# Optimization experiments

Measured on AMD Instinct MI355X. Metric: run time of the kernel, lower is better.

## Reference

```python
"""Hybrid bidirectional encoder block (one layer), Hymba-style parallel head groups.

Layer (pre-RMSNorm, plain residual adds):
  x = x + 1/2 * SwiGLU_1(RMSNorm(x))                      # macaron half-step FFN (before mixing)
  h = RMSNorm(x); z = h @ W_in                            # ONE combined input projection
  z -> [c_q | c_kv | k_rope | u | v]
    group B (8 heads): multi-head latent attention (low-rank q / kv, decoupled shared rotary key),
                       bidirectional, 128-query blocks swept with lax.map
    group A (8 channel groups x 128): chunked gMLP spatial gating u * (W_s v + b), chunks of 128
                       positions, full (unmasked) 128x128 position-mixing matrix per group
  x = x + W_out @ concat[RMSNorm(o_B), RMSNorm(o_A)]       # ONE output projection
  x = x + 1/2 * SwiGLU_2(RMSNorm(x))                      # macaron half-step FFN (after mixing)
Final RMSNorm.

Inputs:  x_prompt (BATCH, SEQ, D_MODEL), x_sample (DEC_BATCH, DEC_SEQ, D_MODEL), weights.
Outputs: (y_prompt (BATCH, SEQ, D_MODEL), y_sample (DEC_BATCH, DEC_SEQ, D_MODEL)).
"""
import math
import jax, jax.numpy as jnp
from jax import lax

D_MODEL = 2048
BATCH = 1
SEQ = 8192
DEPTH = 1
DEC_BATCH = 16
DEC_SEQ = 2048

MIX_WIDTH = D_MODEL
MLA_HEADS = 8
MLA_V_DIM = 128
MLA_NOPE_DIM = 128
MLA_ROPE_DIM = 64
Q_LORA = 512
KV_LORA = 512
MLA_WIDTH = MLA_HEADS * MLA_V_DIM
GMLP_GROUPS = 8
GMLP_GROUP_DIM = 128
GMLP_WIDTH = GMLP_GROUPS * GMLP_GROUP_DIM
CHUNK = 128
IN_WIDTH = Q_LORA + KV_LORA + MLA_ROPE_DIM + 2 * GMLP_WIDTH
D_FF = 5632
Q_BLOCK = 128
ROPE_THETA = 10000.0
EPS = 1e-6


def rms_norm(x, g):
    xf = x.astype(jnp.float32)
    y = xf * lax.rsqrt(jnp.mean(xf * xf, axis=-1, keepdims=True) + EPS)
    return (y * g.astype(jnp.float32)).astype(x.dtype)


def swiglu(h, w_gate, w_up, w_down):
    return (jax.nn.silu(h @ w_gate) * (h @ w_up)) @ w_down


def rope_tables(seq):
    inv = 1.0 / (ROPE_THETA ** (jnp.arange(0, MLA_ROPE_DIM, 2, dtype=jnp.float32) / MLA_ROPE_DIM))
    ang = jnp.arange(seq, dtype=jnp.float32)[:, None] * inv[None, :]
    return jnp.cos(ang), jnp.sin(ang)


def apply_rope(x, cos, sin):
    half = x.shape[-1] // 2
    x1 = x[..., :half].astype(jnp.float32)
    x2 = x[..., half:].astype(jnp.float32)
    out = jnp.concatenate([x1 * cos - x2 * sin, x1 * sin + x2 * cos], axis=-1)
    return out.astype(x.dtype)


def mla_attention(q_nope, q_rope, k_nope, k_rope, v):
    B, S, H, _ = q_nope.shape
    nblk = S // Q_BLOCK
    scale = 1.0 / math.sqrt(MLA_NOPE_DIM + MLA_ROPE_DIM)
    qn = jnp.moveaxis(q_nope.reshape(B, nblk, Q_BLOCK, H, MLA_NOPE_DIM), 1, 0)
    qr = jnp.moveaxis(q_rope.reshape(B, nblk, Q_BLOCK, H, MLA_ROPE_DIM), 1, 0)

    def block(args):
        qn_b, qr_b = args
        s = (jnp.einsum('bqhd,bkhd->bhqk', qn_b, k_nope, preferred_element_type=jnp.float32)
             + jnp.einsum('bqhd,bkd->bhqk', qr_b, k_rope, preferred_element_type=jnp.float32))
        p = jax.nn.softmax(s * scale, axis=-1).astype(v.dtype)
        return jnp.einsum('bhqk,bkhd->bqhd', p, v)

    o = lax.map(block, (qn, qr))
    return jnp.moveaxis(o, 0, 1).reshape(B, S, H * MLA_V_DIM)


def chunked_spatial_gating(u, v, g_v, w_s, b_s):
    B, S, _ = u.shape
    n = S // CHUNK
    vn = rms_norm(v.reshape(B, S, GMLP_GROUPS, GMLP_GROUP_DIM),
                  g_v.reshape(GMLP_GROUPS, GMLP_GROUP_DIM))
    vn = vn.reshape(B, n, CHUNK, GMLP_GROUPS, GMLP_GROUP_DIM)
    s = jnp.einsum('gij,bnjgc->bnigc', w_s, vn) + jnp.transpose(b_s)[None, None, :, :, None]
    return u * s.reshape(B, S, GMLP_WIDTH)


def encoder_layer(x, g_ffn1, w1_gate, w1_up, w1_down, g_mix, w_in, g_q, w_q_b, g_kv, w_kv_b,
                  g_v, w_s, b_s, g_out_attn, g_out_gmlp, w_out, g_ffn2, w2_gate, w2_up, w2_down):
    B, S, _ = x.shape
    x = x + 0.5 * swiglu(rms_norm(x, g_ffn1), w1_gate, w1_up, w1_down)

    z = rms_norm(x, g_mix) @ w_in
    o1 = Q_LORA
    o2 = o1 + KV_LORA
    o3 = o2 + MLA_ROPE_DIM
    o4 = o3 + GMLP_WIDTH
    c_q, c_kv, k_rope, u, v = z[..., :o1], z[..., o1:o2], z[..., o2:o3], z[..., o3:o4], z[..., o4:]

    cos, sin = rope_tables(S)
    q = (rms_norm(c_q, g_q) @ w_q_b).reshape(B, S, MLA_HEADS, MLA_NOPE_DIM + MLA_ROPE_DIM)
    q_nope = q[..., :MLA_NOPE_DIM]
    q_rope = apply_rope(q[..., MLA_NOPE_DIM:], cos[None, :, None, :], sin[None, :, None, :])
    kv = (rms_norm(c_kv, g_kv) @ w_kv_b).reshape(B, S, MLA_HEADS, MLA_NOPE_DIM + MLA_V_DIM)
    k_nope = kv[..., :MLA_NOPE_DIM]
    v_att = kv[..., MLA_NOPE_DIM:]
    k_rope = apply_rope(k_rope, cos[None], sin[None])
    o_attn = mla_attention(q_nope, q_rope, k_nope, k_rope, v_att)

    o_gmlp = chunked_spatial_gating(jax.nn.gelu(u), jax.nn.gelu(v), g_v, w_s, b_s)

    o = jnp.concatenate([rms_norm(o_attn, g_out_attn), rms_norm(o_gmlp, g_out_gmlp)], axis=-1)
    x = x + o @ w_out

    x = x + 0.5 * swiglu(rms_norm(x, g_ffn2), w2_gate, w2_up, w2_down)
    return x


def setup_inputs(seed: int = 0) -> dict:
    key = jax.random.key(seed)
    ks = iter(jax.random.split(key, 32))
    f32 = jnp.float32

    def nrm(shape, fan_in):
        return jax.random.normal(next(ks), shape, f32) * (fan_in ** -0.5)

    def gain(shape):
        return 1.0 + 0.01 * jax.random.normal(next(ks), shape, f32)

    L = DEPTH
    H = MLA_HEADS
    return {
        "x_prompt": jax.random.normal(next(ks), (BATCH, SEQ, D_MODEL), f32),
        "x_sample": jax.random.normal(next(ks), (DEC_BATCH, DEC_SEQ, D_MODEL), f32),
        "g_ffn1": gain((L, D_MODEL)),
        "w1_gate": nrm((L, D_MODEL, D_FF), D_MODEL),
        "w1_up": nrm((L, D_MODEL, D_FF), D_MODEL),
        "w1_down": nrm((L, D_FF, D_MODEL), D_FF),
        "g_mix": gain((L, D_MODEL)),
        "w_in": nrm((L, D_MODEL, IN_WIDTH), D_MODEL),
        "g_q": gain((L, Q_LORA)),
        "w_q_b": nrm((L, Q_LORA, H * (MLA_NOPE_DIM + MLA_ROPE_DIM)), Q_LORA),
        "g_kv": gain((L, KV_LORA)),
        "w_kv_b": nrm((L, KV_LORA, H * (MLA_NOPE_DIM + MLA_V_DIM)), KV_LORA),
        "g_v": gain((L, GMLP_WIDTH)),
        "w_s": nrm((L, GMLP_GROUPS, CHUNK, CHUNK), CHUNK),
        "b_s": 1.0 + 0.01 * jax.random.normal(next(ks), (L, GMLP_GROUPS, CHUNK), f32),
        "g_out_attn": gain((L, MLA_WIDTH)),
        "g_out_gmlp": gain((L, GMLP_WIDTH)),
        "w_out": nrm((L, MIX_WIDTH, D_MODEL), MIX_WIDTH),
        "g_ffn2": gain((L, D_MODEL)),
        "w2_gate": nrm((L, D_MODEL, D_FF), D_MODEL),
        "w2_up": nrm((L, D_MODEL, D_FF), D_MODEL),
        "w2_down": nrm((L, D_FF, D_MODEL), D_FF),
        "g_final": gain((D_MODEL,)),
    }


def _trunk(x, g_ffn1, w1_gate, w1_up, w1_down, g_mix, w_in, g_q, w_q_b, g_kv, w_kv_b,
           g_v, w_s, b_s, g_out_attn, g_out_gmlp, w_out, g_ffn2, w2_gate, w2_up, w2_down, g_final):
    for l in range(DEPTH):
        x = encoder_layer(x, g_ffn1[l], w1_gate[l], w1_up[l], w1_down[l], g_mix[l], w_in[l],
                          g_q[l], w_q_b[l], g_kv[l], w_kv_b[l], g_v[l], w_s[l], b_s[l],
                          g_out_attn[l], g_out_gmlp[l], w_out[l], g_ffn2[l],
                          w2_gate[l], w2_up[l], w2_down[l])
    return rms_norm(x, g_final)


def reference(x_prompt, x_sample, g_ffn1, w1_gate, w1_up, w1_down, g_mix, w_in, g_q, w_q_b,
              g_kv, w_kv_b, g_v, w_s, b_s, g_out_attn, g_out_gmlp, w_out, g_ffn2,
              w2_gate, w2_up, w2_down, g_final):
    y_prompt = _trunk(x_prompt, g_ffn1, w1_gate, w1_up, w1_down, g_mix, w_in, g_q, w_q_b,
                      g_kv, w_kv_b, g_v, w_s, b_s, g_out_attn, g_out_gmlp, w_out, g_ffn2,
                      w2_gate, w2_up, w2_down, g_final)
    y_sample = _trunk(x_sample, g_ffn1, w1_gate, w1_up, w1_down, g_mix, w_in, g_q, w_q_b,
                      g_kv, w_kv_b, g_v, w_s, b_s, g_out_attn, g_out_gmlp, w_out, g_ffn2,
                      w2_gate, w2_up, w2_down, g_final)
    return (y_prompt, y_sample)
```

## Files before the change

kernel.hip:

```cpp
#include <hip/hip_runtime.h>
#include <hip/hip_cooperative_groups.h>
#include <cstdio>
#include <cstdint>
namespace cg = cooperative_groups;

#ifndef FP8_FFN1
#define FP8_FFN1 0
#endif
#ifndef FP8_FFN2
#define FP8_FFN2 1
#endif
constexpr float W8SCALE = 32.f;
#ifndef FP8_DOWN2
#define FP8_DOWN2 1
#endif
constexpr float ACT8SCALE = 8.f, W8MAX = 256.f;
#ifndef MK_ONE_LAUNCH
#define MK_ONE_LAUNCH 1
#endif

__device__ __forceinline__ int tid_of(int wv) { int l; asm volatile("v_mbcnt_lo_u32_b32 %0, -1, 0\n\tv_mbcnt_hi_u32_b32 %0, -1, %0" : "=v"(l)); return wv * 64 + l; }
template <int MASK> __device__ __forceinline__ float xor_get(float v) { return __int_as_float(__builtin_amdgcn_ds_swizzle(__float_as_int(v), 0x1F | (MASK << 10))); }
__device__ __forceinline__ float xor32_sum(float v) { auto rr = __builtin_amdgcn_permlane32_swap(__float_as_uint(v), __float_as_uint(v), false, false); return __uint_as_float(rr[0]) + __uint_as_float(rr[1]); }
namespace pg8 {
// ... 132 lines not shown
        f32x4 csv[2][2];
#pragma unroll
        for (int bj = 0; bj < 2; ++bj)
#pragma unroll
            for (int n = 0; n < 2; ++n) csv[bj][n] = HAS_CS ? *(const f32x4*)(cs + col0 + bj * HALF + n * 16) * (csmul * alpha) : (f32x4){alpha, alpha, alpha, alpha};
#pragma unroll
        for (int ai = 0; ai < 2; ++ai)
#pragma unroll
            for (int m = 0; m < 4; ++m) { const int row = row0 + ai * HALF + m * 16; const size_t off = (size_t)row * ldc + col0; float sq = 0.f;
#pragma unroll
                for (int bj = 0; bj < 2; ++bj)
#pragma unroll
                    for (int n = 0; n < 2; ++n) { const size_t p = off + bj * HALF + n * 16; f32x4 b;
                        if constexpr (BASE16) { const u32x2v wb = *(const u32x2v*)((const bf16_t*)base + p); b = (f32x4){__uint_as_float(wb.x << 16), __uint_as_float(wb.x & 0xffff0000u), __uint_as_float(wb.y << 16), __uint_as_float(wb.y & 0xffff0000u)}; }
                        else b = *(const f32x4*)((const float*)base + p);
                        const f32x4 v = b + acc[ai][bj][m][n] * csv[bj][n]; if constexpr (HAS_OUT) *(f32x4*)(out + p) = v;
                        if constexpr (HAS_XB) { u32x2v w; w.x = cvt_pk_bf16(v[0], v[1]); w.y = cvt_pk_bf16(v[2], v[3]); *(u32x2v*)(xb + p) = w; }
                        if constexpr (HAS_X8) { int w8 = __builtin_amdgcn_cvt_pk_fp8_f32(v[0], v[1], 0, false); w8 = __builtin_amdgcn_cvt_pk_fp8_f32(v[2], v[3], w8, true); *(int*)(x8 + p) = w8; }
                        sq += (v[0] * v[0] + v[1] * v[1]) + (v[2] * v[2] + v[3] * v[3]); }
                if constexpr (HAS_SS) { sq += xor_get<16>(sq); sq = xor32_sum(sq); if (fq == 0) ss_add(ss + row, sq); } }
    }
};

template <class Epi, class Sched, bool ALIGN_EPI = false, bool SP2 = false, int MODE = 0>
__device__ __forceinline__ void gemm_phase(PG8_LAS unsigned char* lds, const Gemm g, const Sched S, const Epi E, const int wv) {
    const int tid = tid_of(wv), wid = __builtin_amdgcn_readfirstlane(tid >> 6), lane = tid & 63, wr = wid >> 2, wc = wid & 3, fr = lane & 15, fq = lane >> 4;
    constexpr bool FP8 = MODE == 1, BYTE_ELEMS = MODE != 0; constexpr int ES = BYTE_ELEMS ? 1 : 2;
    const int K = g.K, nt = K * ES / 128;
    unsigned voffA[2], voffB[2];
#pragma unroll
    for (int i = 0; i < 2; ++i) { int R, C; stage_rc(tid * 16 + i * 8192, R, C); const int Rb = Epi::PERM ? ((R & ~31) + perm32(R & 31)) : R;
        voffA[i] = (unsigned)(R * g.lda * ES + C * 2); voffB[i] = (unsigned)(Rb * g.ldb * ES + C * 2); }
    const size_t roffA = (size_t)64 * g.lda * ES, roffB = (size_t)64 * g.ldb * ES;
    const size_t kstep = (size_t)(BK * 2);
    const size_t hstepA = (size_t)HALF * g.lda * ES, hstepB = (size_t)HALF * g.ldb * ES;
    const size_t tstepA = 2 * hstepA, tstepB = 2 * hstepB;
    const unsigned ldsw = (unsigned)wid * 1024u;
    const int aoff = lds_byte(wr * 64 + fr, fq * 8), boff = lds_byte(wc * 32 + fr, fq * 8);
#define PG8_SA(b, h) (((b) * 2 + (h)) * HTB)
#define PG8_SB(b, h) ((4 + (b) * 2 + (h)) * HTB)
#define PG8_STAGE(bufoff, gbase, voff) do { _Pragma("unroll") for (int _i = 0; _i < 2; ++_i) \
        __builtin_amdgcn_global_load_lds((const unsigned*)((const char*)(gbase) + (BYTE_ELEMS ? _i * r##voff + (v##voff)[0] : (v##voff)[_i])), (PG8_LAS unsigned*)(lds + (bufoff) + ldsw + _i * 8192), 16, 0, 0); } while (0)
#define PG8_LDA(dst, b, h) do { _Pragma("unroll") for (int m = 0; m < 4; ++m) _Pragma("unroll") for (int k = 0; k < 2; ++k) dst[m][k] = *(const PG8_LAS bf16x8*)(lds + PG8_SA(b, h) + aoff + m * 2048 + k * 1024); } while (0)
#define PG8_LDB(dst, b, h) do { _Pragma("unroll") for (int n = 0; n < 2; ++n) _Pragma("unroll") for (int k = 0; k < 2; ++k) dst[n][k] = *(const PG8_LAS bf16x8*)(lds + PG8_SB(b, h) + boff + n * 2048 + k * 1024); } while (0)
#define PG8_MMA(ai, bj, At, Bt) do { __builtin_amdgcn_s_setprio(1); if constexpr (FP8) { _Pragma("unroll") for (int m = 0; m < 4; ++m) _Pragma("unroll") for (int n = 0; n < 2; ++n) \
        acc[ai][bj][m][n] = __builtin_amdgcn_mfma_scale_f32_16x16x128_f8f6f4(cat8(Bt[n][0], Bt[n][1]), cat8(At[m][0], At[m][1]), acc[ai][bj][m][n], 0, 0, 0, 0, 0, 0); } \
      else if constexpr (MODE == 2) { _Pragma("unroll") for (int m = 0; m < 4; ++m) _Pragma("unroll") for (int n = 0; n < 2; ++n) _Pragma("unroll") for (int k = 0; k < 2; ++k) \
// ... 20 lines not shown
    S.a_ready(cur);
    if constexpr (SP2) {
        PG8_STAGE(PG8_SB(0, 0), cB, offB); PG8_STAGE(PG8_SB(0, 1), cB + hstepB, offB); PG8_STAGE(PG8_SA(0, 0), cA, offA); PG8_STAGE(PG8_SA(0, 1), cA + hstepA, offA);
        if (wr == 1) PG8_BAR;
        PG8_WAIT_V(2); PG8_BAR;
        PG8_STAGE(PG8_SB(1, 0), cB + kstep, offB); PG8_STAGE(PG8_SA(1, 0), cA + kstep, offA); PG8_STAGE(PG8_SB(1, 1), cB + hstepB + kstep, offB);
        PG8_WAIT_V(6); PG8_BAR;
    } else {
        PG8_STAGE(PG8_SB(0, 0), cB, offB); PG8_STAGE(PG8_SA(0, 0), cA, offA); PG8_STAGE(PG8_SB(0, 1), cB + hstepB, offB); PG8_STAGE(PG8_SA(0, 1), cA + hstepA, offA);
        if (wr == 1) PG8_BAR;
        PG8_WAIT_V(4); PG8_BAR;
        PG8_STAGE(PG8_SB(1, 0), cB + kstep, offB); PG8_STAGE(PG8_SA(1, 0), cA + kstep, offA); PG8_STAGE(PG8_SB(1, 1), cB + hstepB + kstep, offB);
        PG8_WAIT_V(6); PG8_BAR;
    }
    for (;;) {
        const bool has_next = S.next(ui + 1, nxt);
        const char* nA = has_next ? (const char*)g.A + (size_t)nxt.pm * tstepA : cA; const char* nB = has_next ? (const char*)g.Bt + (size_t)nxt.pn * tstepB : cB;
        for (int t = 0; t < nt; t += 2) {
            const bool last = (t == nt - 2);
            const char* a1 = cA + (size_t)(t + 1) * kstep;
            const char* a2 = last ? nA : cA + (size_t)(t + 2) * kstep; const char* b2 = last ? nB : cB + (size_t)(t + 2) * kstep;
            const char* a3 = a2 + kstep; const char* b3 = b2 + kstep;
            if (last && has_next) S.a_ready(nxt);
            if constexpr (SP2) {
            PG8_LDB(B0, 0, 0); PG8_LDB(B1, 0, 1); PG8_SCHED; PG8_LDA(At, 0, 0); PG8_STAGE(PG8_SA(1, 1), a1 + hstepA, offA);
            PG8_WAIT_V(8); PG8_WAIT_L(0); PG8_BAR; PG8_MMA(0, 0, At, B0); PG8_MMA(0, 1, At, B1); PG8_BAR; PG8_SCHED;
            PG8_LDA(At, 0, 1); PG8_STAGE(PG8_SB(0, 0), b2, offB); PG8_STAGE(PG8_SB(0, 1), b2 + hstepB, offB); PG8_STAGE(PG8_SA(0, 0), a2, offA);
            PG8_WAIT_V(8); PG8_WAIT_L(0); PG8_BAR; PG8_MMA(1, 0, At, B0); PG8_MMA(1, 1, At, B1); PG8_BAR; PG8_SCHED;
            PG8_LDB(B0, 1, 0); PG8_LDB(B1, 1, 1); PG8_SCHED; PG8_LDA(At, 1, 0); PG8_STAGE(PG8_SA(0, 1), a2 + hstepA, offA);
            PG8_WAIT_V(8); PG8_WAIT_L(0); PG8_BAR; PG8_MMA(0, 0, At, B0); PG8_MMA(0, 1, At, B1); PG8_BAR; PG8_SCHED;
            PG8_LDA(At, 1, 1); PG8_STAGE(PG8_SB(1, 0), b3, offB); PG8_STAGE(PG8_SB(1, 1), b3 + hstepB, offB); PG8_STAGE(PG8_SA(1, 0), a3, offA);
            PG8_WAIT_V(8); PG8_WAIT_L(0); PG8_BAR; PG8_MMA(1, 0, At, B0); PG8_MMA(1, 1, At, B1); PG8_BAR; PG8_SCHED;
            } else {
            PG8_LDB(B0, 0, 0); PG8_SCHED; PG8_LDA(At, 0, 0); PG8_STAGE(PG8_SA(1, 1), a1 + hstepA, offA);
            PG8_WAIT_L(8); PG8_BAR; PG8_WAIT_L(0); PG8_MMA(0, 0, At, B0); PG8_BAR; PG8_SCHED;
            PG8_LDB(B1, 0, 1); PG8_STAGE(PG8_SB(0, 0), b2, offB);
            PG8_BAR; PG8_WAIT_L(0); PG8_MMA(0, 1, At, B1); PG8_BAR;
            PG8_LDA(At, 0, 1); PG8_STAGE(PG8_SA(0, 0), a2, offA);
            PG8_BAR; PG8_WAIT_L(0); PG8_MMA(1, 0, At, B0); PG8_BAR; PG8_SCHED;
            PG8_STAGE(PG8_SB(0, 1), b2 + hstepB, offB);
            PG8_WAIT_V(6); PG8_BAR; PG8_MMA(1, 1, At, B1); PG8_BAR;
            PG8_LDB(B0, 1, 0); PG8_SCHED; PG8_LDA(At, 1, 0); PG8_STAGE(PG8_SA(0, 1), a2 + hstepA, offA);
            PG8_WAIT_L(8); PG8_BAR; PG8_WAIT_L(0); PG8_MMA(0, 0, At, B0); PG8_BAR; PG8_SCHED;
            PG8_LDB(B1, 1, 1); PG8_STAGE(PG8_SB(1, 0), b3, offB);
            PG8_BAR; PG8_WAIT_L(0); PG8_MMA(0, 1, At, B1); PG8_BAR;
            PG8_LDA(At, 1, 1); PG8_STAGE(PG8_SA(1, 0), a3, offA);
// ... 304 lines not shown
}
__device__ __forceinline__ int v_st(int k, int c) { const int kk = (k & ~0xC) | ((k & 4) << 1) | ((k & 8) >> 1); return ((kk >> 3) * 4 + (c >> 5)) * 512 + ((kk & 7) * 32 + (c & 31)) * 2; }
__device__ __forceinline__ int v_rd_base(int lane) { return ((lane & 3) << 3) | (((lane >> 2) & 3) << 6) | (((lane >> 4) & 1) << 5) | (((lane >> 5) & 1) << 8); }
constexpr int v_rd_off(int d0, int ks, int half) { return d0 * 512 + ks * 4096 + half * 2048; }
template <int OFF> __device__ __forceinline__ s16x4 tr_read(int vb) {
  s16x4 r; asm volatile("ds_read_b64_tr_b16 %0, %1 offset:%2" : "=&v"(r) : "v"(vb), "i"(OFF) : "memory"); return r;
}
template <int D0> __device__ __forceinline__ void pv_one(f32x16& od, int vb, bf16x8 pa0, bf16x8 pa1, bf16x8 pa2, bf16x8 pa3) {
  const s16x4 l0 = tr_read<v_rd_off(D0, 0, 0)>(vb), h0 = tr_read<v_rd_off(D0, 0, 1)>(vb), l1 = tr_read<v_rd_off(D0, 1, 0)>(vb), h1 = tr_read<v_rd_off(D0, 1, 1)>(vb);
  const s16x4 l2 = tr_read<v_rd_off(D0, 2, 0)>(vb), h2 = tr_read<v_rd_off(D0, 2, 1)>(vb), l3 = tr_read<v_rd_off(D0, 3, 0)>(vb), h3 = tr_read<v_rd_off(D0, 3, 1)>(vb);
  asm volatile("s_waitcnt lgkmcnt(0)" ::: "memory"); SBAR();
#define PK(L, H) (bf16x8){L[0], L[1], L[2], L[3], H[0], H[1], H[2], H[3]}
  od = __builtin_amdgcn_mfma_f32_32x32x16_bf16(pa0, PK(l0, h0), od, 0, 0, 0);
  od = __builtin_amdgcn_mfma_f32_32x32x16_bf16(pa1, PK(l1, h1), od, 0, 0, 0);
  od = __builtin_amdgcn_mfma_f32_32x32x16_bf16(pa2, PK(l2, h2), od, 0, 0, 0);
  od = __builtin_amdgcn_mfma_f32_32x32x16_bf16(pa3, PK(l3, h3), od, 0, 0, 0);
#undef PK
}
__device__ __forceinline__ void pv_d0(f32x16* o, int vb, bf16x8 pa0, bf16x8 pa1, bf16x8 pa2, bf16x8 pa3) {
  pv_one<0>(o[0], vb, pa0, pa1, pa2, pa3); pv_one<1>(o[1], vb, pa0, pa1, pa2, pa3); pv_one<2>(o[2], vb, pa0, pa1, pa2, pa3); pv_one<3>(o[3], vb, pa0, pa1, pa2, pa3);
}

__device__ __forceinline__ void attn_dense_body(const bf16* __restrict__ Qb, const bf16* __restrict__ Kn, const bf16* __restrict__ Kr, const bf16* __restrict__ Vh,
                                                bf16* __restrict__ Ob, int seq, char* lds, const int wv) {
  const int tid = tid_of(wv), wid = tid >> 6, lane = tid & 63, r32 = lane & 31, hi = lane >> 5;
  char* V_lds = lds + OFF_V; char* K_lds = lds + OFF_K; char* KR_lds = lds + OFF_KR;
  float* ws = (float*)(lds + OFF_WS) + wid * 64; float* li_l = ws; float* al_l = ws + 32;
  float m_reg = -1e30f, l_reg = 0; f32x16 o[4] = {}; bf16x8 qr[NQR]; char* ql = lds + OFF_QL + wid * (NQL * 1024) + lane * 16;
  const bf16* Qw = Qb + (long)(wid * QBLK + r32) * LDQ + hi * 8;
#pragma unroll
  for (int d0 = 0; d0 < 12; ++d0) { const bf16x8 t = *reinterpret_cast<const bf16x8*>(Qw + d0 * 16); if (d0 < NQR) qr[d0 < NQR ? d0 : 0] = t; else *reinterpret_cast<bf16x8*>(ql + (d0 - NQR) * 1024) = t; }
  const int sr = tid >> 4, sc = (tid & 15) * 8, vst0 = v_st(sr, sc), vst1 = v_st(32 + sr, sc);
  const int krr = tid >> 3, krc = (tid & 7) * 8;
  const int vb0 = (int)(uintptr_t)V_lds + v_rd_base(lane);
  struct { bf16x8 vs0, vs1, ks0, ks1, kr; } sr_[SDEPTH];
const unsigned offV0 = (unsigned)(sr * LDKV + sc) * 2u, offV1 = (unsigned)((32 + sr) * LDKV + sc) * 2u, offKR = (unsigned)(krr * LDKR + krc) * 2u;
#define SLOAD(i, k0) do { const char* vt_ = (const char*)Vh + (size_t)(k0) * (LDKV * 2); const char* kt_ = (const char*)Kn + (size_t)(k0) * (LDKV * 2); const char* rt_ = (const char*)Kr + (size_t)(k0) * (LDKR * 2); \
    sr_[i].vs0 = *reinterpret_cast<const bf16x8*>(vt_ + offV0); sr_[i].vs1 = *reinterpret_cast<const bf16x8*>(vt_ + offV1); \
    sr_[i].ks0 = *reinterpret_cast<const bf16x8*>(kt_ + offV0); sr_[i].ks1 = *reinterpret_cast<const bf16x8*>(kt_ + offV1); \
    sr_[i].kr = *reinterpret_cast<const bf16x8*>(rt_ + offKR); } while (0)
#define SWRITE(b, i) do { *(bf16x8*)(V_lds + (b) * SHM_V + vst0) = sr_[i].vs0;          \
    *(bf16x8*)(V_lds + (b) * SHM_V + vst1) = sr_[i].vs1; int kc = sc * 2;               \
    *(bf16x8*)(K_lds + (b) * SHM_K + KSWZ(sr, kc)) = sr_[i].ks0;                       \
    *(bf16x8*)(K_lds + (b) * SHM_K + KSWZ(32 + sr, kc)) = sr_[i].ks1;                  \
    *(bf16x8*)(KR_lds + (b) * SHM_KR + KRSWZ(krr, krc * 2)) = sr_[i].kr; } while (0)
#define SWAIT() do { if constexpr (SDEPTH == 2) asm volatile("s_waitcnt vmcnt(5)" ::: "memory"); else asm volatile("s_waitcnt vmcnt(0)" ::: "memory"); } while (0)
#define RESC(a) do { if (__any((a) < 1.f)) { if (hi == 0) al_l[r32] = (a); asm volatile("s_waitcnt lgkmcnt(0)" ::: "memory"); \
// ... 11 lines not shown
    pv_d0(o, vb0, pa0, pa1, pa2, pa3); partialSM(pB0, pB1, m_reg, mnB, alB);
    __syncthreads(); SWAIT(); SWRITE(0, SE);
    RESC(alB); __syncthreads();
    SBAR(); qkt(pA0, pA1, K_lds, KR_lds, qr, ql, r32, hi);
    finishSM(pB0, pB1, alB, l_reg, pa0, pa1, pa2, pa3); SBAR();
    if (SDEPTH == 1 || j + 3 < NT) SLOAD(SE, (j + 1 + SDEPTH) * KVBLK); SBAR();
    pv_d0(o, vb0 + SHM_V, pa0, pa1, pa2, pa3); partialSM(pA0, pA1, m_reg, mnA, alA);
    __syncthreads(); SWAIT(); SWRITE(1, SO);
    RESC(alA); __syncthreads();
  }
  SBAR(); qkt(pB0, pB1, K_lds + SHM_K, KR_lds + SHM_KR, qr, ql, r32, hi);
  finishSM(pA0, pA1, alA, l_reg, pa0, pa1, pa2, pa3); SBAR();
  pv_d0(o, vb0, pa0, pa1, pa2, pa3); partialSM(pB0, pB1, m_reg, mnB, alB);
  __syncthreads(); RESC(alB);
  finishSM(pB0, pB1, alB, l_reg, pa0, pa1, pa2, pa3); SBAR();
  pv_d0(o, vb0 + SHM_V, pa0, pa1, pa2, pa3);
  if (hi == 0) li_l[r32] = l_reg; asm volatile("s_waitcnt lgkmcnt(0)" ::: "memory");
  float rli[16];
#pragma unroll
  for (int r = 0; r < 16; ++r) rli[r] = __builtin_amdgcn_rcpf(li_l[crow(r, hi)]);
  bf16* Ow = Ob + (long)(wid * QBLK) * LDO;
#pragma unroll
  for (int r = 0; r < 16; ++r) { int orow = crow(r, hi);
#pragma unroll
    for (int d0 = 0; d0 < 4; ++d0) Ow[(long)orow * LDO + d0 * 32 + r32] = (bf16)(cvtpk(o[d0][r] * rli[r], 0.f) & 0xffffu); }
#undef SLOAD
#undef SWRITE
#undef SWAIT
#undef RESC
}
}

__device__ __forceinline__ void gmlp_unit(const bf16* Z, const bf16* Wsp, const float* b_s, const float* g_v, bf16* O, int chunk, int g, char* lds, const int wv) {
  const int tid = tid_of(wv), wid = tid >> 6, lane = tid & 63, r32 = lane & 31, hi = lane >> 5;
  constexpr int PITCH = 136;
  bf16* VT = (bf16*)lds;
  const bf16* Zc = Z + (size_t)chunk * 128 * ZW;
  bf16x8 af[8];
  { const bf16* Ar = Wsp + (size_t)g * 16384 + (size_t)((wid & 3) * 32 + r32) * 128 + hi * 8;
#pragma unroll
    for (int k = 0; k < 8; ++k) af[k] = *reinterpret_cast<const bf16x8*>(Ar + k * 16); }
  __syncthreads();
  {
    const int j = tid >> 2, cg = tid & 3; u32x4 w[4]; float sq = 0.f;
    const bf16* zr = Zc + (size_t)j * ZW + Z_V + g * 128 + cg * 8;
#pragma unroll
    for (int i = 0; i < 4; ++i) w[i] = *(const u32x4*)(zr + 32 * i);
#pragma unroll
    for (int i = 0; i < 4; ++i) { float f[8]; unpack8(w[i], f);
#pragma unroll
      for (int e = 0; e < 8; ++e) sq += f[e] * f[e]; }
    sq += xor_get<1>(sq); sq += xor_get<2>(sq);
    const float rs = __builtin_amdgcn_rsqf(sq * (1.f / 128.f) + EPS);
#pragma unroll
    for (int i = 0; i < 4; ++i) { const int c0 = (cg + 4 * i) * 8; float f[8]; unpack8(w[i], f);
      const float* gp = g_v + g * 128 + c0; const f32x4 g0 = *(const f32x4*)gp, g1 = *(const f32x4*)(gp + 4);
      unsigned p0 = pk2(f[0] * rs * g0.x, f[1] * rs * g0.y), p1 = pk2(f[2] * rs * g0.z, f[3] * rs * g0.w), p2 = pk2(f[4] * rs * g1.x, f[5] * rs * g1.y), p3 = pk2(f[6] * rs * g1.z, f[7] * rs * g1.w);
      if (cg & 1) { const unsigned t = p0; p0 = p1; p1 = p2; p2 = p3; p3 = t; }
      if (cg & 2) { unsigned t = p0; p0 = p2; p2 = t; t = p1; p1 = p3; p3 = t; }
      const unsigned q[4] = {p0, p1, p2, p3};
#pragma unroll
      for (int d = 0; d < 4; ++d) { const int dd = (d + cg) & 3; VT[(c0 + 2 * dd) * PITCH + j] = (bf16)(q[d] & 0xffff); VT[(c0 + 2 * dd + 1) * PITCH + j] = (bf16)(q[d] >> 16); } }
  }
  __syncthreads();
  const int ib = (wid & 3) * 32, cb = (wid >> 2) * 64;
  f32x16 a0 = {}, a1 = {};
#pragma unroll
  for (int k = 0; k < 8; ++k) {
    const bf16x8 b0 = *reinterpret_cast<const bf16x8*>(VT + (cb + r32) * PITCH + k * 16 + hi * 8);
    const bf16x8 b1 = *reinterpret_cast<const bf16x8*>(VT + (cb + 32 + r32) * PITCH + k * 16 + hi * 8);
    a0 = __builtin_amdgcn_mfma_f32_32x32x16_bf16(b0, af[k], a0, 0, 0, 0);
    a1 = __builtin_amdgcn_mfma_f32_32x32x16_bf16(b1, af[k], a1, 0, 0, 0);
  }
  { const int i = ib + r32; const float bb = b_s[g * 128 + i]; const size_t row = (size_t)chunk * 128 + i;
    const bf16* up = Z + row * ZW + Z_U + g * 128 + cb + 4 * hi; bf16* op = O + row * DM + 1024 + g * 128 + cb + 4 * hi;
#pragma unroll
    for (int q = 0; q < 4; ++q) {
      const u32x2 w0 = *(const u32x2*)(up + 8 * q), w1 = *(const u32x2*)(up + 32 + 8 * q);
      u32x2 o0, o1;
      o0.x = pk2(bf_lo(w0.x) * (a0[4 * q + 0] + bb), bf_hi(w0.x) * (a0[4 * q + 1] + bb)); o0.y = pk2(bf_lo(w0.y) * (a0[4 * q + 2] + bb), bf_hi(w0.y) * (a0[4 * q + 3] + bb));
      o1.x = pk2(bf_lo(w1.x) * (a1[4 * q + 0] + bb), bf_hi(w1.x) * (a1[4 * q + 1] + bb)); o1.y = pk2(bf_lo(w1.y) * (a1[4 * q + 2] + bb), bf_hi(w1.y) * (a1[4 * q + 3] + bb));
      *(u32x2*)(op + 8 * q) = o0; *(u32x2*)(op + 32 + 8 * q) = o1; } }
}

#define XB_TMO      128
#define XB_XCNT(j)  (256  + 64 * (j))
#define XB_XSUB(j)  (1280 + 64 * (j))
#define XB_XGEN(j)  (2304 + 64 * (j))
#define XB_TOP      3328
#define XB_TOPGEN   3392
#define XCD_BAR_WORDS 3456
#define XB_SPIN_CAP (1u << 18)
__device__ __forceinline__ unsigned xb_ld(unsigned* p)              { return __hip_atomic_load(p, __ATOMIC_RELAXED, __HIP_MEMORY_SCOPE_AGENT); }
__device__ __forceinline__ unsigned xb_add(unsigned* p, unsigned v) { return __hip_atomic_fetch_add(p, v, __ATOMIC_RELAXED, __HIP_MEMORY_SCOPE_AGENT); }
__device__ __forceinline__ unsigned xb_xcc_id() { return (unsigned)__builtin_amdgcn_s_getreg((3 << 11) | 20) & 0xFu; }
#define XB_SPIN(cond, bar) do { unsigned _sp = 0; while (cond) { __builtin_amdgcn_s_sleep(1); \
    if ((++_sp & 255u) == 0u) { if (xb_ld(&(bar)[XB_TMO])) break; if (_sp > XB_SPIN_CAP) { atomicAdd(&(bar)[XB_TMO], 1u); break; } } } } while (0)
struct XcdBarrier { unsigned* bar; unsigned x; volatile LAS unsigned* st; };
__device__ __forceinline__ XcdBarrier xcd_barrier_post(unsigned* bar, volatile LAS unsigned* st) {
    XcdBarrier b; b.bar = bar; b.x = xb_xcc_id(); b.st = st;
    if (threadIdx.x == 0) (void)xb_add(&bar[XB_XCNT(b.x)], 1u);
    return b;
}
__device__ __forceinline__ void xcd_barrier_complete(unsigned* bar, unsigned x, unsigned& nloc, unsigned& nx) {
    const unsigned G = gridDim.x * gridDim.y * gridDim.z;
// ... 19 lines not shown
        const unsigned old = xb_add(&bar[XB_XSUB(b.x)], 1u);
        const unsigned gen = old / nloc;
        if (old + 1u == (gen + 1u) * nloc) {
            __builtin_amdgcn_fence(__ATOMIC_RELEASE, "agent");
            asm volatile("s_waitcnt vmcnt(0)" ::: "memory");
            const unsigned og = xb_add(&bar[XB_TOP], 1u);
            const unsigned tg = og / nx;
            if (og + 1u == (tg + 1u) * nx) xb_add(&bar[XB_TOPGEN], 1u);
            else XB_SPIN(xb_ld(&bar[XB_TOPGEN]) == tg, bar);
            __builtin_amdgcn_fence(__ATOMIC_ACQUIRE, "agent");
            xb_add(&bar[XB_XGEN(b.x)], 1u);
            asm volatile("s_waitcnt vmcnt(0)" ::: "memory");
        } else {
            XB_SPIN(xb_ld(&bar[XB_XGEN(b.x)]) == gen, bar);
            __builtin_amdgcn_fence(__ATOMIC_ACQUIRE, "agent");
            asm volatile("s_waitcnt vmcnt(0)" ::: "memory");
        }
    }
    __syncthreads();
}

struct Args { const float* in[23]; float* out; unsigned char* ws; int ph_lo, ph_hi; };

template <class Epi, int MODE = 0>
__device__ __forceinline__ void run_gemm(LAS unsigned char* lds, const void* A, int lda, const void* Bt, int ldb, int M, int N, int K, const Epi E, const int wv, int base = -1, int stride = 0, int cnt = 0x7fffffff) {
    pg8::Gemm g{A, Bt, M, N, K, lda, ldb}; pg8::StaticOrder S; S.init(M, N, (int)gridDim.x, (int)blockIdx.x);
    if (base >= 0) { S.base = base; S.stride = stride; } S.cnt = cnt;
    pg8::gemm_phase<Epi, pg8::StaticOrder, true, true, MODE>(lds, g, S, E, wv);
}

__global__ void __launch_bounds__(512) mk_fwd(Args args) {
    extern __shared__ __attribute__((aligned(16))) unsigned char lds_raw[];
    LAS unsigned char* lds = (LAS unsigned char*)lds_raw;
    const int G = gridDim.x;
    const int wv = __builtin_amdgcn_readfirstlane(threadIdx.x >> 6);
    volatile LAS unsigned* bar_st = (volatile LAS unsigned*)(lds + (LDS_BYTES - 64));
    if (threadIdx.x < 2) bar_st[threadIdx.x] = 0u;
    __syncthreads();
    unsigned* barw = (unsigned*)(args.ws);
    XcdBarrier xbar; xbar.bar = barw; xbar.x = 0; xbar.st = bar_st;
#define LANE_INIT const int tid = tid_of(wv), lane = tid & 63, wave = wv, gw = blockIdx.x * 8 + wave, NGW = G * 8; (void)tid; (void)lane; (void)gw; (void)NGW;
#define PH_WS unsigned char* ws = args.ws; float* X = args.out; (void)X; (void)ws;
#define x_p (args.in[0])
#define x_s (args.in[1])
#define g_ffn1 (args.in[2])
#define w1_gate (args.in[3])
#define w1_up (args.in[4])
#define w1_down (args.in[5])
#define g_mix (args.in[6])
#define w_in (args.in[7])
#define g_q (args.in[8])
// ... 17 lines not shown
#define W2U ((bf16*)(ws + WS_W2U))
#define W2D ((bf16*)(ws + WS_W2D))
#define WIN ((bf16*)(ws + WS_WIN))
#define WQ ((bf16*)(ws + WS_WQ))
#define WKV ((bf16*)(ws + WS_WKV))
#define WOUT ((bf16*)(ws + WS_WOUT))
#define WSP ((bf16*)(ws + WS_WSP))
#define H ((bf16*)(ws + WS_H))
#define ACT ((bf16*)(ws + WS_ACT))
#define Z ((bf16*)(ws + WS_Z))
#define Q ((bf16*)(ws + WS_Q))
#define KV ((bf16*)(ws + WS_KV))
#define H2 ((bf16*)(ws + WS_H2))
#define X1B ((bf16*)X)
#define X2B ((bf16*)X + (size_t)T * DM)
#define CM ((float*)(ws + WS_CM))
#define RS1 ((float*)(ws + WS_RS))
#define RS2 ((float*)(ws + WS_RS) + T)
#define SS ((pg8::u64*)(ws + WS_SS))
#define SS1 (SS)
#define SS3 (SS + T)
#define SSQ (SS + 2 * T)
#define SSKV (SS + 3 * T)
#define IN(k) true
#define SEAM(k) do { if ((k) == 0) { cg::this_grid().sync(); xbar = xcd_barrier_post(barw, bar_st); } else xcd_barrier(xbar, wv); } while (0)

    if (IN(0)) {
        PH_WS LANE_INIT
        LAS float* scr = (LAS float*)(lds + wave * 16640);
        constexpr int I_UP = (DM / 64) * (DFF / 64), I_DN = (DFF / 64) * (DM / 64), I_IN = (DM / 64) * (3136 / 64), I_Q = (512 / 64) * (QW / 64), I_KV = (512 / 64) * (KVW / 64), I_OUT = (DM / 64) * (DM / 64);
        constexpr int I_CM = 4 * (DFF / 64), I_CMD = 4 * (DM / 64); constexpr int NITEMS = 4 * I_CM + I_CMD + 2 * I_DN + I_IN + I_Q + I_KV + I_OUT;
        for (int it = gw; it < NITEMS; it += NGW) {
            int r = it;
            if (r < 4 * I_CM) {
                const int mat = r / I_CM, it2 = r % I_CM;
                p0_colmax_item(mat == 0 ? w1_gate : mat == 1 ? w1_up : mat == 2 ? w2_gate : w2_up, DM, DFF, CM + mat * DFF, it2, lane, mat >= 2 ? g_ffn2 : nullptr); continue; } r -= 4 * I_CM;
            if (r < I_CMD) { p0_colmax_item(w2_down, DFF, DM, CM + 4 * DFF, r, lane, nullptr); continue; } r -= I_CMD;
            if (r < I_DN) { p0_transpose_item(w1_down, DFF, DM, W1D, 0, scr, r, lane); continue; } r -= I_DN;
            if (r < I_DN) { if (!FP8_DOWN2) p0_transpose_item(w2_down, DFF, DM, W2D, 0, scr, r, lane); continue; } r -= I_DN;
            if (r < I_IN) { p0_transpose_item(w_in, DM, 3136, WIN, 3, scr, r, lane, g_mix); continue; } r -= I_IN;
            if (r < I_Q) { p0_transpose_item(w_q_b, 512, QW, WQ, 4, scr, r, lane, g_q); continue; } r -= I_Q;
            if (r < I_KV) { p0_transpose_item(w_kv_b, 512, KVW, WKV, 0, scr, r, lane, g_kv); continue; } r -= I_KV;
            p0_transpose_item(w_out, DM, DM, WOUT, 0, scr, r, lane);
        }
        const int gt = blockIdx.x * 512 + tid, NGT = G * 512;
        if (blockIdx.x == 0) for (int i = tid; i < XCD_BAR_WORDS; i += 512) barw[i] = 0u;
        for (int i = gt; i < 192 * DM / 8; i += NGT) ((u32x4*)(WIN + (size_t)1088 * DM))[i] = (u32x4){0u, 0u, 0u, 0u};
        for (int i = gt; i < 4 * T / 2; i += NGT) ((u32x4*)SS)[i] = (u32x4){0u, 0u, 0u, 0u};
        for (int i = gt; i < 8 * 128 * 128 / 2; i += NGT) ((unsigned*)WSP)[i] = pk2(w_s[2 * i], w_s[2 * i + 1]);
        for (int i = gt; i < 8192 * 32; i += NGT) { const int pos = i >> 5, k = i & 31; const double a = (double)pos * c_inv_rev[k]; const float fr = (float)(a - floor(a));
            rope[(size_t)pos * 64 + k] = __builtin_amdgcn_cosf(fr); rope[(size_t)pos * 64 + 32 + k] = __builtin_amdgcn_sinf(fr); }
        for (int m = gw; m < T; m += NGW) { const float* xr = (m < TP ? x_p + (size_t)m * DM : x_s + (size_t)(m - TP) * DM);
            rms_row_to_i8(xr, g_ffn1, (unsigned char*)H + (size_t)m * DM, RS1 + m, lane); }
    }
    SEAM(0);
    {
        PH_WS LANE_INIT
        LAS float* scr = (LAS float*)(lds + wave * 16640);
        constexpr int I_UP = (DM / 64) * (DFF / 64), I_DN8 = FP8_DOWN2 ? (DFF / 64) * (DM / 64) : 0;
        for (int it = gw; it < I_DN8; it += NGW) p0_transpose_item8(w2_down, DFF, DM, (unsigned char*)W2D, 0, scr, it, lane, nullptr, 1.f, CM + 4 * DFF);
        for (int it = gw; it < 4 * I_UP; it += NGW) { const int mat = it / I_UP, r = it % I_UP;
            p0_transpose_item_i8(mat == 0 ? w1_gate : mat == 1 ? w1_up : mat == 2 ? w2_gate : w2_up, DM, DFF, (unsigned char*)(mat < 2 ? W1U : W2U), 1 + (mat & 1), scr, r, lane, mat >= 2 ? g_ffn2 : nullptr, CM + mat * DFF); }
    }
    SEAM(20);
    if (IN(1)) { PH_WS pg8::EpiSwiGLU<false> E{ACT, DFF, RS1, CM, CM + DFF, 1.f / 127.f}; run_gemm<pg8::EpiSwiGLU<false>, 2>(lds, H, DM, W1U, DM, T, 2 * DFF, DM, E, wv); }
    SEAM(1);
    if (IN(2)) { PH_WS
        { pg8::EpiResid<true, false, 1, true, false, false, false> E{x_p, nullptr, DM, X1B, SS1, nullptr, nullptr, 1.f}; run_gemm(lds, ACT, DFF, W1D, DFF, TP, DM, DFF, E, wv); }
        { pg8::EpiResid<true, false, 1, true, false, false, false> E{x_s, nullptr, DM, X1B + (size_t)TP * DM, SS1 + TP, nullptr, nullptr, 1.f}; run_gemm(lds, ACT + (size_t)TP * DFF, DFF, W1D, DFF, TS, DM, DFF, E, wv); }
    }
    SEAM(2);
    const bool rebal = (G == 256);
    if (IN(3)) { PH_WS pg8::EpiZ E{Z, ZW, SS1, SSQ, SSKV, rope}; run_gemm(lds, X1B, DM, WIN, DM, T, ZW, DM, E, wv, -1, 0, rebal ? 8 : 0x7fffffff); }
    SEAM(3);
    if (IN(4)) { PH_WS
        const int c_ = (int)blockIdx.x;
        if (rebal && c_ < 32) { pg8::EpiZ E{Z, ZW, SS1, SSQ, SSKV, rope}; run_gemm(lds, X1B, DM, WIN, DM, T, ZW, DM, E, wv, 2048 + c_, 256, 1); }
        { pg8::EpiQRope E{Q, QW, rope, SSQ};
          if (!rebal) run_gemm(lds, Z, ZW, WQ, 512, T, QW, 512, E, wv);
          else if (c_ >= 32) run_gemm(lds, Z, ZW, WQ, 512, T, QW, 512, E, wv, c_ - 32, 224, 4);
          else run_gemm(lds, Z, ZW, WQ, 512, T, QW, 512, E, wv, 896 + c_, 32, 2); }
        { pg8::EpiBf16 E{KV, KVW, SSKV, 1.f / 512.f}; run_gemm(lds, Z + 512, ZW, WKV, 512, T, KVW, 512, E, wv); }
    }
    SEAM(4);
    if (IN(5)) { PH_WS
        const int c = blockIdx.x;
        for (int u = c; u < (T / 128) * 8; u += G) gmlp_unit(Z, WSP, b_s, g_v, H, u >> 3, u & 7, (char*)lds_raw, wv);
        for (int u = c; u < 256 + 1024; u += G) {
            int head, row0, krow0, seq;
            if (u < 256) { head = u & 7; row0 = (u >> 3) * 256; krow0 = 0; seq = TP; }
            else { const int v = u - 256; head = v & 7; const int idx = v >> 3; const int sq = idx >> 3, qb = idx & 7; krow0 = TP + sq * 2048; row0 = krow0 + qb * 256; seq = 2048; }
            __syncthreads();
            att::attn_dense_body(Q + (size_t)row0 * QW + head * 192, KV + (size_t)krow0 * KVW + head * 256, Z + (size_t)krow0 * ZW + Z_KR, KV + (size_t)krow0 * KVW + head * 256 + 128,
                                 H + (size_t)row0 * DM + head * 128, seq, (char*)lds_raw, wv);
        }
    }
    SEAM(5);
    if (IN(6)) { PH_WS LANE_INIT for (int m = gw; m < T; m += NGW) onorm_row(H + (size_t)m * DM, g_out_attn, g_out_gmlp, lane); }
    SEAM(6);
    if (IN(7)) { PH_WS pg8::EpiResid<true, false, 2, false, false, true, false> E{X1B, nullptr, DM, X2B, nullptr, nullptr, nullptr, 1.f}; run_gemm(lds, H, DM, WOUT, DM, T, DM, DM, E, wv); }
    SEAM(7);
    { PH_WS LANE_INIT for (int m = gw; m < T; m += NGW) bf16_row_to_i8(X2B + (size_t)m * DM, (unsigned char*)H + (size_t)m * DM, RS2 + m, lane); }
    SEAM(7);
    if (IN(8)) { PH_WS pg8::EpiSwiGLU<FP8_DOWN2 != 0> E{ACT, DFF, RS2, CM + 2 * DFF, CM + 3 * DFF, 1.f / 127.f}; run_gemm<pg8::EpiSwiGLU<FP8_DOWN2 != 0>, 2>(lds, H, DM, W2U, DM, T, 2 * DFF, DM, E, wv); }
    SEAM(8);
    if (IN(9)) { PH_WS pg8::EpiResid<true, false, 1, true, FP8_DOWN2 != 0, true, false> E{X2B, nullptr, DM, H2, SS3, nullptr, CM + 4 * DFF, 1.f / (W8MAX * ACT8SCALE)}; run_gemm<pg8::EpiResid<true, false, 1, true, FP8_DOWN2 != 0, true, false>, FP8_DOWN2 ? 1 : 0>(lds, ACT, DFF, W2D, DFF, T, DM, DFF, E, wv); }
    SEAM(9);
    if (IN(10)) {
        PH_WS LANE_INIT
        for (int m = gw; m < T; m += NGW) { const u32x4* hr = (const u32x4*)(H2 + (size_t)m * DM) + lane; f32x4* xr = (f32x4*)(X + (size_t)m * DM); const float rs = __builtin_amdgcn_rsqf(pg8::ss_get(SS3 + m) * (1.f / DM) + EPS);
            u32x4 w[4];
#pragma unroll
            for (int j = 0; j < 4; ++j) w[j] = hr[64 * j];
#pragma unroll
            for (int j = 0; j < 4; ++j) { float f[8]; unpack8(w[j], f); const int c8 = (lane + 64 * j) * 2; const f32x4 g0 = ((const f32x4*)g_final)[c8], g1 = ((const f32x4*)g_final)[c8 + 1];
                xr[c8] = (f32x4){f[0] * rs * g0.x, f[1] * rs * g0.y, f[2] * rs * g0.z, f[3] * rs * g0.w}; xr[c8 + 1] = (f32x4){f[4] * rs * g1.x, f[5] * rs * g1.y, f[6] * rs * g1.z, f[7] * rs * g1.w}; } }
    }
#undef IN
#undef SEAM
}

extern "C" void kernel_launch(void* const* d_in, const int* in_sizes, int n_in, void* d_out, int out_size, void* d_ws, size_t ws_size, hipStream_t stream) {
    static int grid = 0;
// ... 20 lines not shown
```

Measured before the change: 5.415 ms.

## Fuse output RMSNorms into attention/gMLP epilogues and W_out GEMM

Removes the separate per-row output normalization pass and its grid barrier. The attention and gMLP writers now accumulate per-row sums of squares for their halves, the norm gains are folded into the transposed W_out weights, and the W_out GEMM applies the per-row scales. The attention scale is applied by rescaling the accumulator by a ratio at the K midpoint, and the gMLP scale in the epilogue. This saves a full read/write of H and one grid-wide sync, at the cost of extra atomics and a mid-loop accumulator rescale. The unnormalized bf16 H could also lose some precision.

```diff
diff --git a/kernel.hip b/kernel.hip
--- a/kernel.hip
+++ b/kernel.hip
@@ -178,7 +178,40 @@
     }
 };
 
-template <class Epi, class Sched, bool ALIGN_EPI = false, bool SP2 = false, int MODE = 0>
+struct EpiMix {
+    static constexpr bool PERM = false, AFTER_DRAIN = false;
+    const bf16_t* base; bf16_t* xb; int ldc; const u64* ssa; const u64* ssg;
+    __device__ __forceinline__ void mid(f32x4 (&acc)[2][2][4][2], const Unit& u, int wr, int fr) const {
+        const int row0 = u.pm * BM + wr * 64 + fr;
+#pragma unroll
+        for (int ai = 0; ai < 2; ++ai)
+#pragma unroll
+            for (int m = 0; m < 4; ++m) { const int row = row0 + ai * HALF + m * 16;
+                const float ra = __builtin_amdgcn_rsqf(ss_get(ssa + row) * (1.f / 1024.f) + 1e-6f), rg = __builtin_amdgcn_rsqf(ss_get(ssg + row) * (1.f / 1024.f) + 1e-6f);
+                const float ratio = ra * __builtin_amdgcn_rcpf(rg);
+#pragma unroll
+                for (int bj = 0; bj < 2; ++bj)
+#pragma unroll
+                    for (int n = 0; n < 2; ++n) acc[ai][bj][m][n] = acc[ai][bj][m][n] * ratio; }
+    }
+    __device__ __forceinline__ void operator()(const f32x4 (&acc)[2][2][4][2], const Unit& u, int wr, int wc, int fr, int fq) const {
+        typedef unsigned u32x2v __attribute__((ext_vector_type(2)));
+        const int row0 = u.pm * BM + wr * 64 + fr; const int col0 = u.pn * BM + wc * 32 + 4 * fq;
+#pragma unroll
+        for (int ai = 0; ai < 2; ++ai)
+#pragma unroll
+            for (int m = 0; m < 4; ++m) { const int row = row0 + ai * HALF + m * 16; const size_t off = (size_t)row * ldc + col0;
+                const float rg = __builtin_amdgcn_rsqf(ss_get(ssg + row) * (1.f / 1024.f) + 1e-6f);
+#pragma unroll
+                for (int bj = 0; bj < 2; ++bj)
+#pragma unroll
+                    for (int n = 0; n < 2; ++n) { const size_t p = off + bj * HALF + n * 16; const u32x2v wb = *(const u32x2v*)(base + p);
+                        const f32x4 b = {__uint_as_float(wb.x << 16), __uint_as_float(wb.x & 0xffff0000u), __uint_as_float(wb.y << 16), __uint_as_float(wb.y & 0xffff0000u)};
+                        const f32x4 v = b + acc[ai][bj][m][n] * rg; u32x2v w; w.x = cvt_pk_bf16(v[0], v[1]); w.y = cvt_pk_bf16(v[2], v[3]); *(u32x2v*)(xb + p) = w; } }
+    }
+};
+
+template <class Epi, class Sched, bool ALIGN_EPI = false, bool SP2 = false, int MODE = 0, bool MID = false>
 __device__ __forceinline__ void gemm_phase(PG8_LAS unsigned char* lds, const Gemm g, const Sched S, const Epi E, const int wv) {
     const int tid = tid_of(wv), wid = __builtin_amdgcn_readfirstlane(tid >> 6), lane = tid & 63, wr = wid >> 2, wc = wid & 3, fr = lane & 15, fq = lane >> 4;
     constexpr bool FP8 = MODE == 1, BYTE_ELEMS = MODE != 0; constexpr int ES = BYTE_ELEMS ? 1 : 2;
@@ -245,6 +278,7 @@
             const char* a2 = last ? nA : cA + (size_t)(t + 2) * kstep; const char* b2 = last ? nB : cB + (size_t)(t + 2) * kstep;
             const char* a3 = a2 + kstep; const char* b3 = b2 + kstep;
             if (last && has_next) S.a_ready(nxt);
+            if constexpr (MID) { if (t == nt / 2) { const int t3 = tid_of(wv); E.mid(acc, cur, wid >> 2, t3 & 15); } }
             if constexpr (SP2) {
             PG8_LDB(B0, 0, 0); PG8_LDB(B1, 0, 1); PG8_SCHED; PG8_LDA(At, 0, 0); PG8_STAGE(PG8_SA(1, 1), a1 + hstepA, offA);
             PG8_WAIT_V(8); PG8_WAIT_L(0); PG8_BAR; PG8_MMA(0, 0, At, B0); PG8_MMA(0, 1, At, B1); PG8_BAR; PG8_SCHED;
@@ -595,7 +629,7 @@
 }
 
 __device__ __forceinline__ void attn_dense_body(const bf16* __restrict__ Qb, const bf16* __restrict__ Kn, const bf16* __restrict__ Kr, const bf16* __restrict__ Vh,
-                                                bf16* __restrict__ Ob, int seq, char* lds, const int wv) {
+                                                bf16* __restrict__ Ob, pg8::u64* ssa, int seq, char* lds, const int wv) {
   const int tid = tid_of(wv), wid = tid >> 6, lane = tid & 63, r32 = lane & 31, hi = lane >> 5;
   char* V_lds = lds + OFF_V; char* K_lds = lds + OFF_K; char* KR_lds = lds + OFF_KR;
   float* ws = (float*)(lds + OFF_WS) + wid * 64; float* li_l = ws; float* al_l = ws + 32;
@@ -653,8 +687,11 @@
   bf16* Ow = Ob + (long)(wid * QBLK) * LDO;
 #pragma unroll
   for (int r = 0; r < 16; ++r) { int orow = crow(r, hi);
-#pragma unroll
-    for (int d0 = 0; d0 < 4; ++d0) Ow[(long)orow * LDO + d0 * 32 + r32] = (bf16)(cvtpk(o[d0][r] * rli[r], 0.f) & 0xffffu); }
+    float sq = 0.f;
+#pragma unroll
+    for (int d0 = 0; d0 < 4; ++d0) { const float v = o[d0][r] * rli[r]; sq += v * v; Ow[(long)orow * LDO + d0 * 32 + r32] = (bf16)(cvtpk(v, 0.f) & 0xffffu); }
+    sq += xor_get<1>(sq); sq += xor_get<2>(sq); sq += xor_get<4>(sq); sq += xor_get<8>(sq); sq += xor_get<16>(sq);
+    if (r32 == 0) pg8::ss_add(ssa + wid * QBLK + orow, sq); }
 #undef SLOAD
 #undef SWRITE
 #undef SWAIT
@@ -662,7 +699,7 @@
 }
 }
 
-__device__ __forceinline__ void gmlp_unit(const bf16* Z, const bf16* Wsp, const float* b_s, const float* g_v, bf16* O, int chunk, int g, char* lds, const int wv) {
+__device__ __forceinline__ void gmlp_unit(const bf16* Z, const bf16* Wsp, const float* b_s, const float* g_v, bf16* O, pg8::u64* ssg, int chunk, int g, char* lds, const int wv) {
   const int tid = tid_of(wv), wid = tid >> 6, lane = tid & 63, r32 = lane & 31, hi = lane >> 5;
   constexpr int PITCH = 136;
   bf16* VT = (bf16*)lds;
@@ -705,13 +742,19 @@
   }
   { const int i = ib + r32; const float bb = b_s[g * 128 + i]; const size_t row = (size_t)chunk * 128 + i;
     const bf16* up = Z + row * ZW + Z_U + g * 128 + cb + 4 * hi; bf16* op = O + row * DM + 1024 + g * 128 + cb + 4 * hi;
+    float sq = 0.f;
 #pragma unroll
     for (int q = 0; q < 4; ++q) {
       const u32x2 w0 = *(const u32x2*)(up + 8 * q), w1 = *(const u32x2*)(up + 32 + 8 * q);
       u32x2 o0, o1;
+      { const float uu[8] = {bf_lo(w0.x), bf_hi(w0.x), bf_lo(w0.y), bf_hi(w0.y), bf_lo(w1.x), bf_hi(w1.x), bf_lo(w1.y), bf_hi(w1.y)};
+#pragma unroll
+        for (int e = 0; e < 4; ++e) { const float v0 = uu[e] * (a0[4 * q + e] + bb), v1 = uu[4 + e] * (a1[4 * q + e] + bb); sq += v0 * v0 + v1 * v1; } }
       o0.x = pk2(bf_lo(w0.x) * (a0[4 * q + 0] + bb), bf_hi(w0.x) * (a0[4 * q + 1] + bb)); o0.y = pk2(bf_lo(w0.y) * (a0[4 * q + 2] + bb), bf_hi(w0.y) * (a0[4 * q + 3] + bb));
       o1.x = pk2(bf_lo(w1.x) * (a1[4 * q + 0] + bb), bf_hi(w1.x) * (a1[4 * q + 1] + bb)); o1.y = pk2(bf_lo(w1.y) * (a1[4 * q + 2] + bb), bf_hi(w1.y) * (a1[4 * q + 3] + bb));
-      *(u32x2*)(op + 8 * q) = o0; *(u32x2*)(op + 32 + 8 * q) = o1; } }
+      *(u32x2*)(op + 8 * q) = o0; *(u32x2*)(op + 32 + 8 * q) = o1; }
+    sq = xor32_sum(sq);
+    if (hi == 0) pg8::ss_add(ssg + row, sq); }
 }
 
 #define XB_TMO      128
@@ -777,11 +820,11 @@
 
 struct Args { const float* in[23]; float* out; unsigned char* ws; int ph_lo, ph_hi; };
 
-template <class Epi, int MODE = 0>
+template <class Epi, int MODE = 0, bool MID = false>
 __device__ __forceinline__ void run_gemm(LAS unsigned char* lds, const void* A, int lda, const void* Bt, int ldb, int M, int N, int K, const Epi E, const int wv, int base = -1, int stride = 0, int cnt = 0x7fffffff) {
     pg8::Gemm g{A, Bt, M, N, K, lda, ldb}; pg8::StaticOrder S; S.init(M, N, (int)gridDim.x, (int)blockIdx.x);
     if (base >= 0) { S.base = base; S.stride = stride; } S.cnt = cnt;
-    pg8::gemm_phase<Epi, pg8::StaticOrder, true, true, MODE>(lds, g, S, E, wv);
+    pg8::gemm_phase<Epi, pg8::StaticOrder, true, true, MODE, MID>(lds, g, S, E, wv);
 }
 
 __global__ void __launch_bounds__(512) mk_fwd(Args args) {
@@ -845,6 +888,8 @@
 #define SS3 (SS + T)
 #define SSQ (SS + 2 * T)
 #define SSKV (SS + 3 * T)
+#define SSA (SS + 4 * T)
+#define SSG (SS + 5 * T)
 #define IN(k) true
 #define SEAM(k) do { if ((k) == 0) { cg::this_grid().sync(); xbar = xcd_barrier_post(barw, bar_st); } else xcd_barrier(xbar, wv); } while (0)
 
@@ -864,12 +909,12 @@
             if (r < I_IN) { p0_transpose_item(w_in, DM, 3136, WIN, 3, scr, r, lane, g_mix); continue; } r -= I_IN;
             if (r < I_Q) { p0_transpose_item(w_q_b, 512, QW, WQ, 4, scr, r, lane, g_q); continue; } r -= I_Q;
             if (r < I_KV) { p0_transpose_item(w_kv_b, 512, KVW, WKV, 0, scr, r, lane, g_kv); continue; } r -= I_KV;
-            p0_transpose_item(w_out, DM, DM, WOUT, 0, scr, r, lane);
+            p0_transpose_item(w_out, DM, DM, WOUT, 0, scr, r, lane, (r / (DM / 64)) < 16 ? g_out_attn : g_out_gmlp - 1024);
         }
         const int gt = blockIdx.x * 512 + tid, NGT = G * 512;
         if (blockIdx.x == 0) for (int i = tid; i < XCD_BAR_WORDS; i += 512) barw[i] = 0u;
         for (int i = gt; i < 192 * DM / 8; i += NGT) ((u32x4*)(WIN + (size_t)1088 * DM))[i] = (u32x4){0u, 0u, 0u, 0u};
-        for (int i = gt; i < 4 * T / 2; i += NGT) ((u32x4*)SS)[i] = (u32x4){0u, 0u, 0u, 0u};
+        for (int i = gt; i < 6 * T / 2; i += NGT) ((u32x4*)SS)[i] = (u32x4){0u, 0u, 0u, 0u};
         for (int i = gt; i < 8 * 128 * 128 / 2; i += NGT) ((unsigned*)WSP)[i] = pk2(w_s[2 * i], w_s[2 * i + 1]);
         for (int i = gt; i < 8192 * 32; i += NGT) { const int pos = i >> 5, k = i & 31; const double a = (double)pos * c_inv_rev[k]; const float fr = (float)(a - floor(a));
             rope[(size_t)pos * 64 + k] = __builtin_amdgcn_cosf(fr); rope[(size_t)pos * 64 + 32 + k] = __builtin_amdgcn_sinf(fr); }
@@ -908,20 +953,18 @@
     SEAM(4);
     if (IN(5)) { PH_WS
         const int c = blockIdx.x;
-        for (int u = c; u < (T / 128) * 8; u += G) gmlp_unit(Z, WSP, b_s, g_v, H, u >> 3, u & 7, (char*)lds_raw, wv);
+        for (int u = c; u < (T / 128) * 8; u += G) gmlp_unit(Z, WSP, b_s, g_v, H, SSG, u >> 3, u & 7, (char*)lds_raw, wv);
         for (int u = c; u < 256 + 1024; u += G) {
             int head, row0, krow0, seq;
             if (u < 256) { head = u & 7; row0 = (u >> 3) * 256; krow0 = 0; seq = TP; }
             else { const int v = u - 256; head = v & 7; const int idx = v >> 3; const int sq = idx >> 3, qb = idx & 7; krow0 = TP + sq * 2048; row0 = krow0 + qb * 256; seq = 2048; }
             __syncthreads();
             att::attn_dense_body(Q + (size_t)row0 * QW + head * 192, KV + (size_t)krow0 * KVW + head * 256, Z + (size_t)krow0 * ZW + Z_KR, KV + (size_t)krow0 * KVW + head * 256 + 128,
-                                 H + (size_t)row0 * DM + head * 128, seq, (char*)lds_raw, wv);
+                                 H + (size_t)row0 * DM + head * 128, SSA + row0, seq, (char*)lds_raw, wv);
         }
     }
     SEAM(5);
-    if (IN(6)) { PH_WS LANE_INIT for (int m = gw; m < T; m += NGW) onorm_row(H + (size_t)m * DM, g_out_attn, g_out_gmlp, lane); }
-    SEAM(6);
-    if (IN(7)) { PH_WS pg8::EpiResid<true, false, 2, false, false, true, false> E{X1B, nullptr, DM, X2B, nullptr, nullptr, nullptr, 1.f}; run_gemm(lds, H, DM, WOUT, DM, T, DM, DM, E, wv); }
+    if (IN(7)) { PH_WS pg8::EpiMix E{X1B, X2B, DM, SSA, SSG}; run_gemm<pg8::EpiMix, 0, true>(lds, H, DM, WOUT, DM, T, DM, DM, E, wv); }
     SEAM(7);
     { PH_WS LANE_INIT for (int m = gw; m < T; m += NGW) bf16_row_to_i8(X2B + (size_t)m * DM, (unsigned char*)H + (size_t)m * DM, RS2 + m, lane); }
     SEAM(7);
```

Result: no change. 5.396 ms (-0.3%).
